# Kernel optimization log

Measured on AMD Instinct MI355X. Metric: run time of the kernel, lower is better.

Reference implementation:

```python
import math
import jax, jax.numpy as jnp
from jax import lax

D_MODEL = 1024
BATCH = 4
SEQ = 8192
DEPTH = 2
DEC_BATCH = 4
DEC_SEQ = 4096

EPS = 1e-6
RG_WIDTH = D_MODEL // 2
RG_BLOCKS = 8
RG_BLOCK_DIM = RG_WIDTH // RG_BLOCKS
RG_CONV_W = 4
RG_C = 8.0
DA_HEADS = 8
DA_HEAD_DIM = 64
DA_WIDTH = DA_HEADS * DA_HEAD_DIM
DILATED_PATTERNS = ((128, 1), (512, 4), (2048, 16))
DA_HALF_STEPS = 64
DA_BLOCK = 64
AB_IN_COLS = 2 * RG_WIDTH + 3 * DA_WIDTH
MLA_HEADS = 16
MLA_Q_RANK = 384
MLA_KV_RANK = 256
MLA_NOPE = 64
MLA_ROPE = 32
MLA_V = 64
MLA_QK = MLA_NOPE + MLA_ROPE
MLA_IN_COLS = MLA_Q_RANK + MLA_KV_RANK + MLA_ROPE
MLA_Q_BLOCK = 128
ROPE_THETA = 10000.0
FFN_HIDDEN = int(math.ceil(8 * D_MODEL / 3 / 256) * 256)
NEG_BIG = -1e30
N_AB = (DEPTH + 1) // 2
N_C = DEPTH // 2


def _rmsnorm(x, g):
    xf = x.astype(jnp.float32)
    y = xf * lax.rsqrt(jnp.mean(xf * xf, axis=-1, keepdims=True) + EPS)
    return (y * g.astype(jnp.float32)).astype(x.dtype)


def _swiglu(h, w_gate, w_up, w_down):
    return (jax.nn.silu(h @ w_gate) * (h @ w_up)) @ w_down


def _depthwise_conv(x, w):
    C = x.shape[-1]
    return lax.conv_general_dilated(
        x, w[:, None, :], window_strides=(1,), padding=[(2, 1)],
        dimension_numbers=("NWC", "WIO", "NWC"), feature_group_count=C)


def _lin_combine(c1, c2):
    a1, b1 = c1
    a2, b2 = c2
    return a1 * a2, a2 * b1 + b2


def _rglru_direction(x, w_a, b_a, w_i, b_i, lam, reverse):
    B, S, C = x.shape
    xb = x.reshape(B, S, RG_BLOCKS, RG_BLOCK_DIM)
    r = jax.nn.sigmoid(jnp.einsum("bshi,hij->bshj", xb, w_a).reshape(B, S, C) + b_a)
    gi = jax.nn.sigmoid(jnp.einsum("bshi,hij->bshj", xb, w_i).reshape(B, S, C) + b_i)
    log_a = -RG_C * r * jax.nn.softplus(-lam.astype(jnp.float32))
    a = jnp.exp(log_a)
    u = jnp.sqrt(-jnp.expm1(2.0 * log_a)) * (gi * x)
    _, h = lax.associative_scan(_lin_combine, (a, u), reverse=reverse, axis=1)
    return h


def _dilated_branch(q, k, v, dil, slopes):
    B, S, H, Dh = q.shape
    L = S // dil
    nb = -(-L // DA_BLOCK)
    Lp = nb * DA_BLOCK

    def to_res(t):
        return t.reshape(B, L, dil, H, Dh).transpose(0, 2, 1, 3, 4)

    qr = jnp.pad(to_res(q), ((0, 0), (0, 0), (0, Lp - L), (0, 0), (0, 0)))
    qr = qr.reshape(B, dil, nb, DA_BLOCK, H, Dh)

    def windows(t):
        tp = jnp.pad(to_res(t), ((0, 0), (0, 0), (DA_BLOCK, Lp - L + DA_BLOCK), (0, 0), (0, 0)))
        tp = tp.reshape(B, dil, nb + 2, DA_BLOCK, H, Dh)
        return jnp.concatenate([tp[:, :, :-2], tp[:, :, 1:-1], tp[:, :, 2:]], axis=3)

    kw = windows(k)
    vw = windows(v)
    s = jnp.einsum("bdnqhc,bdnkhc->bdnhqk", qr, kw,
                   preferred_element_type=jnp.float32) * (1.0 / math.sqrt(Dh))
    qi = jnp.arange(nb)[:, None] * DA_BLOCK + jnp.arange(DA_BLOCK)[None, :]
    kj = jnp.arange(nb)[:, None] * DA_BLOCK - DA_BLOCK + jnp.arange(3 * DA_BLOCK)[None, :]
    rel = kj[:, None, :] - qi[:, :, None]
    valid = (jnp.abs(rel) <= DA_HALF_STEPS) & (kj[:, None, :] >= 0) & (kj[:, None, :] < L)
    dist = (dil * jnp.abs(rel)).astype(jnp.float32)
    bias = -slopes[None, :, None, None] * dist[:, None, :, :]
    s = jnp.where(valid[:, None, :, :], s + bias, NEG_BIG)
    lse = jax.nn.logsumexp(s, axis=-1)
    p = jnp.exp(s - lse[..., None])
    o = jnp.einsum("bdnhqk,bdnkhc->bdnqhc", p, vw.astype(jnp.float32))
    o = o.reshape(B, dil, Lp, H, Dh)[:, :, :L].transpose(0, 2, 1, 3, 4).reshape(B, S, H, Dh)
    lse = lse.transpose(0, 1, 2, 4, 3).reshape(B, dil, Lp, H)[:, :, :L]
    lse = lse.transpose(0, 2, 1, 3).reshape(B, S, H)
    return o, lse


def _alibi_slopes(n):
    return jnp.asarray([2.0 ** (-8.0 * (h + 1) / n) for h in range(n)], dtype=jnp.float32)


def _mixer_ab(h, w_in, conv_w, conv_b, w_a, b_a, w_i, b_i, lam, w_out):
    B, S, _ = h.shape
    proj = h @ w_in
    xr, gate, q, k, v = jnp.split(proj, 5, axis=-1)
    xr = (_depthwise_conv(xr, conv_w) + conv_b).astype(jnp.float32)
    hr = (_rglru_direction(xr, w_a[0], b_a[0], w_i[0], b_i[0], lam[0], False)
          + _rglru_direction(xr, w_a[1], b_a[1], w_i[1], b_i[1], lam[1], True))
    y_rnn = jax.nn.gelu(gate.astype(jnp.float32)) * hr
    q = q.reshape(B, S, DA_HEADS, DA_HEAD_DIM)
    k = k.reshape(B, S, DA_HEADS, DA_HEAD_DIM)
    v = v.reshape(B, S, DA_HEADS, DA_HEAD_DIM)
    slopes = _alibi_slopes(DA_HEADS)
    outs, lses = [], []
    for _, dil in DILATED_PATTERNS:
        o_g, lse_g = _dilated_branch(q, k, v, dil, slopes)
        outs.append(o_g)
        lses.append(lse_g)
    wgt = jax.nn.softmax(jnp.stack(lses, axis=0), axis=0)
    o = jnp.sum(wgt[..., None] * jnp.stack(outs, axis=0), axis=0)
    y = jnp.concatenate([y_rnn, o.reshape(B, S, DA_WIDTH)], axis=-1).astype(h.dtype)
    return y @ w_out


def _rope_tables(S):
    inv_freq = 1.0 / (ROPE_THETA ** (jnp.arange(0, MLA_ROPE, 2, dtype=jnp.float32) / MLA_ROPE))
    ang = jnp.arange(S, dtype=jnp.float32)[:, None] * inv_freq[None, :]
    return jnp.cos(ang), jnp.sin(ang)


def _rope(t, cos, sin):
    t = t.astype(jnp.float32)
    t1, t2 = jnp.split(t, 2, axis=-1)
    c = cos[None, :, None, :]
    s = sin[None, :, None, :]
    return jnp.concatenate([t1 * c - t2 * s, t1 * s + t2 * c], axis=-1)


def _mixer_mla(h, w_in, q_norm, w_qb, kv_norm, w_kvb, w_out, cos, sin):
    B, S, _ = h.shape
    proj = h @ w_in
    cq = proj[..., :MLA_Q_RANK]
    ckv = proj[..., MLA_Q_RANK:MLA_Q_RANK + MLA_KV_RANK]
    k_rope = proj[..., MLA_Q_RANK + MLA_KV_RANK:]
    qh = (_rmsnorm(cq, q_norm) @ w_qb).reshape(B, S, MLA_HEADS, MLA_QK)
    kvh = (_rmsnorm(ckv, kv_norm) @ w_kvb).reshape(B, S, MLA_HEADS, MLA_NOPE + MLA_V)
    q = jnp.concatenate([qh[..., :MLA_NOPE].astype(jnp.float32),
                         _rope(qh[..., MLA_NOPE:], cos, sin)], axis=-1)
    kr = _rope(k_rope[:, :, None, :], cos, sin)
    k = jnp.concatenate([kvh[..., :MLA_NOPE].astype(jnp.float32),
                         jnp.broadcast_to(kr, (B, S, MLA_HEADS, MLA_ROPE))], axis=-1)
    v = kvh[..., MLA_NOPE:].astype(jnp.float32)
    scale = 1.0 / math.sqrt(MLA_QK)
    nq = S // MLA_Q_BLOCK
    qb = q.reshape(B, nq, MLA_Q_BLOCK, MLA_HEADS, MLA_QK).transpose(1, 0, 2, 3, 4)

    def attend(qblk):
        s = jnp.einsum("bqhc,bkhc->bhqk", qblk, k) * scale
        p = jax.nn.softmax(s, axis=-1)
        return jnp.einsum("bhqk,bkhc->bqhc", p, v)

    o = lax.map(attend, qb)
    o = o.transpose(1, 0, 2, 3, 4).reshape(B, S, MLA_HEADS * MLA_V).astype(h.dtype)
    return o @ w_out


def _trunk(x, norm_mix, norm_ffn, norm_final,
           ab_w_in, ab_conv_w, ab_conv_b, rg_w_a, rg_b_a, rg_w_i, rg_b_i, rg_lam, ab_w_out,
           mla_w_in, mla_q_norm, mla_w_qb, mla_kv_norm, mla_w_kvb, mla_w_out,
           ffn_w_gate, ffn_w_up, ffn_w_down):
    S = x.shape[1]
    cos, sin = _rope_tables(S)
    for layer in range(DEPTH):
        h = _rmsnorm(x, norm_mix[layer])
        j = layer // 2
        if layer % 2 == 0:
            y = _mixer_ab(h, ab_w_in[j], ab_conv_w[j], ab_conv_b[j], rg_w_a[j], rg_b_a[j],
                          rg_w_i[j], rg_b_i[j], rg_lam[j], ab_w_out[j])
        else:
            y = _mixer_mla(h, mla_w_in[j], mla_q_norm[j], mla_w_qb[j], mla_kv_norm[j],
                           mla_w_kvb[j], mla_w_out[j], cos, sin)
        x = x + y
        h = _rmsnorm(x, norm_ffn[layer])
        x = x + _swiglu(h, ffn_w_gate[layer], ffn_w_up[layer], ffn_w_down[layer])
    return _rmsnorm(x, norm_final)


def setup_inputs(seed: int = 0) -> dict:
    key = jax.random.key(seed)
    ks = jax.random.split(key, 32)
    f32 = jnp.float32

    def w(k, shape, fan_in, gain=1.0):
        return jax.random.normal(k, shape, f32) * (gain * fan_in ** -0.5)

    def gain(k, shape):
        return 1.0 + 0.02 * jax.random.normal(k, shape, f32)

    def bias(k, shape):
        return 0.02 * jax.random.normal(k, shape, f32)

    a0 = jax.random.uniform(ks[12], (N_AB, 2, RG_WIDTH), f32, 0.9, 0.999)
    return {
        "x_prompt": jax.random.normal(ks[0], (BATCH, SEQ, D_MODEL), f32),
        "x_sample": jax.random.normal(ks[1], (DEC_BATCH, DEC_SEQ, D_MODEL), f32),
        "norm_mix": gain(ks[2], (DEPTH, D_MODEL)),
        "norm_ffn": gain(ks[3], (DEPTH, D_MODEL)),
        "norm_final": gain(ks[4], (D_MODEL,)),
        "ab_w_in": w(ks[5], (N_AB, D_MODEL, AB_IN_COLS), D_MODEL),
        "ab_conv_w": w(ks[6], (N_AB, RG_CONV_W, RG_WIDTH), RG_CONV_W),
        "ab_conv_b": bias(ks[7], (N_AB, RG_WIDTH)),
        "rg_w_a": w(ks[8], (N_AB, 2, RG_BLOCKS, RG_BLOCK_DIM, RG_BLOCK_DIM), RG_BLOCK_DIM),
        "rg_b_a": bias(ks[9], (N_AB, 2, RG_WIDTH)),
        "rg_w_i": w(ks[10], (N_AB, 2, RG_BLOCKS, RG_BLOCK_DIM, RG_BLOCK_DIM), RG_BLOCK_DIM),
        "rg_b_i": bias(ks[11], (N_AB, 2, RG_WIDTH)),
        "rg_lam": jnp.log(a0) - jnp.log1p(-a0),
        "ab_w_out": w(ks[13], (N_AB, RG_WIDTH + DA_WIDTH, D_MODEL), RG_WIDTH + DA_WIDTH, 0.5),
        "mla_w_in": w(ks[14], (N_C, D_MODEL, MLA_IN_COLS), D_MODEL),
        "mla_q_norm": gain(ks[15], (N_C, MLA_Q_RANK)),
        "mla_w_qb": w(ks[16], (N_C, MLA_Q_RANK, MLA_HEADS * MLA_QK), MLA_Q_RANK),
        "mla_kv_norm": gain(ks[17], (N_C, MLA_KV_RANK)),
        "mla_w_kvb": w(ks[18], (N_C, MLA_KV_RANK, MLA_HEADS * (MLA_NOPE + MLA_V)), MLA_KV_RANK),
        "mla_w_out": w(ks[19], (N_C, MLA_HEADS * MLA_V, D_MODEL), MLA_HEADS * MLA_V, 0.5),
        "ffn_w_gate": w(ks[20], (DEPTH, D_MODEL, FFN_HIDDEN), D_MODEL),
        "ffn_w_up": w(ks[21], (DEPTH, D_MODEL, FFN_HIDDEN), D_MODEL),
        "ffn_w_down": w(ks[22], (DEPTH, FFN_HIDDEN, D_MODEL), FFN_HIDDEN, 0.5),
    }


def reference(x_prompt, x_sample, norm_mix, norm_ffn, norm_final,
              ab_w_in, ab_conv_w, ab_conv_b, rg_w_a, rg_b_a, rg_w_i, rg_b_i, rg_lam, ab_w_out,
              mla_w_in, mla_q_norm, mla_w_qb, mla_kv_norm, mla_w_kvb, mla_w_out,
              ffn_w_gate, ffn_w_up, ffn_w_down):
    params = (norm_mix, norm_ffn, norm_final,
              ab_w_in, ab_conv_w, ab_conv_b, rg_w_a, rg_b_a, rg_w_i, rg_b_i, rg_lam, ab_w_out,
              mla_w_in, mla_q_norm, mla_w_qb, mla_kv_norm, mla_w_kvb, mla_w_out,
              ffn_w_gate, ffn_w_up, ffn_w_down)
    y_prompt = _trunk(x_prompt, *params)
    y_sample = _trunk(x_sample, *params)
    return (y_prompt, y_sample)
```

## Files before the change

kernel.hip:

```cpp
#include <hip/hip_runtime.h>
#include <hip/hip_cooperative_groups.h>
#include <cstdint>
#include <cstdio>
namespace cg = cooperative_groups;

#ifndef SINGLE_LAUNCH
#define SINGLE_LAUNCH 1
#endif

typedef unsigned short u16;
typedef short bf16x8 __attribute__((ext_vector_type(8)));
typedef short s16x4 __attribute__((ext_vector_type(4)));
typedef float f32x16 __attribute__((ext_vector_type(16)));
typedef float f32x4 __attribute__((ext_vector_type(4)));
typedef float f32x2 __attribute__((ext_vector_type(2)));
typedef unsigned u32x4 __attribute__((ext_vector_type(4)));
typedef unsigned u32x2 __attribute__((ext_vector_type(2)));
typedef __bf16 bf2_t __attribute__((ext_vector_type(2)));
#define DI __device__ __forceinline__
#define VT ((int)(threadIdx.x & 255))
#define MFMA32(a, b, c) __builtin_amdgcn_mfma_f32_32x32x16_bf16((a), (b), (c), 0, 0, 0)

constexpr int M_TOT = 49152, M_P = 32768, DM = 1024, FH = 2816;
constexpr float LOG2E = 1.4426950408889634f;
// ... 24 lines not shown
constexpr size_t OFF_P2 = 150 * MiB;
constexpr size_t OFF_Q = 150 * MiB;
constexpr size_t OFF_KV = 294 * MiB;
constexpr size_t OFF_Y = 390 * MiB;
constexpr size_t OFF_CARRY = 486 * MiB;
constexpr size_t OFF_BAR = 489 * MiB;
constexpr size_t WS_NEED = 490 * MiB;

struct Params {
  const float* xin0; const float* xin1;
  const float* norm_mix; const float* norm_ffn; const float* norm_final;
  const float* ab_w_in; const float* conv_w; const float* conv_b;
  const float* w_a; const float* b_a; const float* w_i; const float* b_i; const float* lam; const float* ab_w_out;
  const float* mla_w_in; const float* q_norm; const float* w_qb; const float* kv_norm; const float* w_kvb; const float* mla_w_out;
  const float* w_gate; const float* w_up; const float* w_down;
  float* out; char* ws;
};

DI float bf2f(u16 v) { return __uint_as_float(((unsigned)v) << 16); }
DI float bfs2f(short v) { return __uint_as_float(((unsigned)(u16)v) << 16); }
DI unsigned pk2(float lo, float hi) { f32x2 v = {lo, hi}; bf2_t r = __builtin_convertvector(v, bf2_t); return __builtin_bit_cast(unsigned, r); }
DI u16 f2bf(float a) { return (u16)(pk2(a, 0.f) & 0xffffu); }
DI int crow(int r, int hi) { return (r & 3) + 8 * (r >> 2) + 4 * hi; }
DI float sigmoidf_(float x) { return 1.f / (1.f + __expf(-x)); }
DI float pl32_max(float v) { auto rr = __builtin_amdgcn_permlane32_swap(__float_as_uint(v), __float_as_uint(v), false, false); return fmaxf(__uint_as_float(rr[0]), __uint_as_float(rr[1])); }
DI float pl32_sum(float v) { auto rr = __builtin_amdgcn_permlane32_swap(__float_as_uint(v), __float_as_uint(v), false, false); return __uint_as_float(rr[0]) + __uint_as_float(rr[1]); }
DI s16x4 tr_read(unsigned addr) { s16x4 r; asm volatile("ds_read_b64_tr_b16 %0, %1" : "=&v"(r) : "v"(addr) : "memory"); return r; }
#define LGKM0() do { asm volatile("s_waitcnt lgkmcnt(0)" ::: "memory"); __builtin_amdgcn_sched_barrier(0); } while (0)
DI bf16x8 cat4(s16x4 l, s16x4 h) { return (bf16x8){l[0], l[1], l[2], l[3], h[0], h[1], h[2], h[3]}; }
DI bf16x8 pack8(const f32x16& x, int s) {
  u32x4 w = {pk2(x[8 * s + 0], x[8 * s + 1]), pk2(x[8 * s + 2], x[8 * s + 3]), pk2(x[8 * s + 4], x[8 * s + 5]), pk2(x[8 * s + 6], x[8 * s + 7])};
  return __builtin_bit_cast(bf16x8, w);
}
DI void row_info(int m, int& seq_lo, int& S) { if (m < M_P) { seq_lo = m & ~8191; S = 8192; } else { seq_lo = M_P + ((m - M_P) & ~4095); S = 4096; } }

DI void tr_job(const float* __restrict__ src, int K, int N, u16* __restrict__ dst, int mode, float* tile, int bid, int nb, int& rot) {
  const int tk = K >> 6, tn = (N + 63) >> 6, nt = tk * tn;
  const int tx = VT & 63, ty = VT >> 6;
  const int t0 = (bid + nb - rot) % nb, nit = (nt + nb - 1) / nb;
  for (int i = 0; i < nit; ++i) {
    const int t = t0 + i * nb; const bool act = t < nt;
    const int k0 = (t / tn) << 6, n0 = (t % tn) << 6;
    __syncthreads();
    if (act) {
#pragma unroll 4
      for (int r = 0; r < 16; ++r) { const int kk = ty + 4 * r, n = n0 + tx; tile[kk * 65 + tx] = n < N ? src[(size_t)(k0 + kk) * N + n] : 0.f; }
    }
    __syncthreads();
    if (act) {
#pragma unroll 4
// ... 148 lines not shown
          outb[(size_t)(mrow + i * 32 + crow(reg, hi)) * ldo + col] = f2bf(g0 * sigmoidf_(g0) * u0);
        }
    }
  }
}

template <bool FINAL>
DI void rg_phase(const Params& p, char* lds, int bid, int nb) {
  const int tid = VT, lane = tid & 63, wid = tid >> 6, r32 = lane & 31, hi = lane >> 5;
  u16* xcb = (u16*)lds;
  float* A0 = (float*)(lds + 9216);
  float* U0 = (float*)(lds + 9216 + 16384);
  float* A1 = (float*)(lds + 9216 + 32768);
  float* U1 = (float*)(lds + 9216 + 49152);
  u16* raw = (u16*)A1;
  const u16* PROJ = (const u16*)(p.ws + OFF_PROJ);
  const u16* WG = (const u16*)(p.ws + WT_GATES);
  float* SUM = (float*)(p.ws + OFF_SUM);
  const float* CARRY = (const float*)(p.ws + OFF_CARRY);
  u16* Y = (u16*)(p.ws + OFF_Y);
  const int NIT = 768 * 8, nit = (NIT + nb - 1) / nb;
  const int mt = wid >> 1, nt = wid & 1;
  int cb_loaded = -1;
  bf16x8 bfr[2][2][4];
  float w0 = 0.f, w1 = 0.f, w2 = 0.f, w3 = 0.f, cbias = 0.f, bav[2] = {0.f, 0.f}, biv[2] = {0.f, 0.f}, spv[2] = {0.f, 0.f};
  u32x4 rr[3], rg[2], rrn[3], rgn[2];
  auto load_item = [&](int it, u32x4 (&xr)[3], u32x4 (&xg)[2]) {
    const int gc = it >> 3, cb = it & 7, m0 = gc * 64;
    int seq_lo, S; row_info(m0, seq_lo, S); const int seq_hi = seq_lo + S;
#pragma unroll
    for (int i = 0; i < 3; ++i) {
      const int c = tid + 256 * i, row = c >> 3, ch8 = c & 7, m = m0 - 2 + row;
      xr[i] = (c < 536 && m >= seq_lo && m < seq_hi) ? *(const u32x4*)(PROJ + (size_t)m * 2560 + cb * 64 + ch8 * 8) : (u32x4){0u, 0u, 0u, 0u};
    }
    if (FINAL) {
#pragma unroll
      for (int i = 0; i < 2; ++i) { const int c = tid + 256 * i, row = c >> 3, ch8 = c & 7; xg[i] = *(const u32x4*)(PROJ + (size_t)(m0 + row) * 2560 + 512 + cb * 64 + ch8 * 8); }
    }
  };
  { const int it = bid < NIT ? bid : NIT - 1; load_item(it, rr, rg); }
  for (int k = 0; k < nit; ++k) {
    const int it0 = bid + k * nb, it = it0 < NIT ? it0 : NIT - 1;
    const int gc = it >> 3, cb = it & 7, m0 = gc * 64;
    if (cb != cb_loaded) {
      cb_loaded = cb;
#pragma unroll
      for (int dir = 0; dir < 2; ++dir)
#pragma unroll
        for (int g = 0; g < 2; ++g)
#pragma unroll
          for (int ks = 0; ks < 4; ++ks)
            bfr[dir][g][ks] = *(const bf16x8*)(WG + (size_t)((dir * 2 + g) * 8 + cb) * 4096 + (nt * 32 + r32) * 64 + ks * 16 + 8 * hi);
      const int cc = cb * 64 + (tid & 63);
      w0 = p.conv_w[cc]; w1 = p.conv_w[512 + cc]; w2 = p.conv_w[1024 + cc]; w3 = p.conv_w[1536 + cc]; cbias = p.conv_b[cc];
      const int cg_ = cb * 64 + nt * 32 + r32;
#pragma unroll
      for (int dir = 0; dir < 2; ++dir) { bav[dir] = p.b_a[dir * 512 + cg_]; biv[dir] = p.b_i[dir * 512 + cg_]; spv[dir] = log1pf(__expf(-p.lam[dir * 512 + cg_])); }
    }
    __syncthreads();
#pragma unroll
    for (int i = 0; i < 3; ++i) { const int c = tid + 256 * i; if (c < 536) *(u32x4*)(raw + c * 8) = rr[i]; }
    { const int itn0 = bid + (k + 1) * nb, itn = itn0 < NIT ? itn0 : NIT - 1; load_item(itn, rrn, rgn); }
    __syncthreads();
    {
      const int ch = tid & 63, t0 = (tid >> 6) * 16;
      float xm2 = bf2f(raw[(t0) * 64 + ch]), xm1 = bf2f(raw[(t0 + 1) * 64 + ch]), x0 = bf2f(raw[(t0 + 2) * 64 + ch]);
#pragma unroll
      for (int t = t0; t < t0 + 16; ++t) {
        const float xp1 = bf2f(raw[(t + 3) * 64 + ch]);
        xcb[t * 72 + ch] = f2bf(w0 * xm2 + w1 * xm1 + w2 * x0 + w3 * xp1 + cbias);
        xm2 = xm1; xm1 = x0; x0 = xp1;
      }
    }
    __syncthreads();
    {
      bf16x8 af[4];
#pragma unroll
      for (int ks = 0; ks < 4; ++ks) af[ks] = *(const bf16x8*)(xcb + (mt * 32 + r32) * 72 + ks * 16 + 8 * hi);
      const int ch = nt * 32 + r32;
      float xc[16];
#pragma unroll
      for (int reg = 0; reg < 16; ++reg) xc[reg] = bf2f(xcb[(mt * 32 + crow(reg, hi)) * 72 + ch]);
#pragma unroll
      for (int dir = 0; dir < 2; ++dir) {
        f32x16 aa = {}, ai = {};
#pragma unroll
        for (int ks = 0; ks < 4; ++ks) { aa = MFMA32(af[ks], bfr[dir][0][ks], aa); ai = MFMA32(af[ks], bfr[dir][1][ks], ai); }
        float* Ab = dir == 0 ? A0 : A1; float* Ub = dir == 0 ? U0 : U1;
#pragma unroll
        for (int reg = 0; reg < 16; ++reg) {
          const int tok = mt * 32 + crow(reg, hi);
          const float r = sigmoidf_(aa[reg] + bav[dir]), gi = sigmoidf_(ai[reg] + biv[dir]);
          const float la = -8.f * r * spv[dir], a = __expf(la);
          const float mult = sqrtf(fmaxf(0.f, 1.f - __expf(2.f * la)));
          Ab[tok * 64 + ch] = a; Ub[tok * 64 + ch] = mult * gi * xc[reg];
        }
      }
    }
    __syncthreads();
    if (wid < 2) {
      const int dir = wid, ch = lane, c = cb * 64 + ch;
      float* Ab = dir == 0 ? A0 : A1; float* Ub = dir == 0 ? U0 : U1;
      if (!FINAL) {
        float h = 0.f, P = 1.f;
#pragma unroll 16
        for (int kk = 0; kk < 64; ++kk) { const int t = dir == 0 ? kk : 63 - kk; const float a = Ab[t * 64 + ch], u = Ub[t * 64 + ch]; h = a * h + u; P *= a; }
        SUM[(size_t)((gc * 2 + dir) * 2 + 0) * 512 + c] = P; SUM[(size_t)((gc * 2 + dir) * 2 + 1) * 512 + c] = h;
      } else {
        float h = CARRY[(size_t)(gc * 2 + dir) * 512 + c];
#pragma unroll 16
        for (int kk = 0; kk < 64; ++kk) { const int t = dir == 0 ? kk : 63 - kk; const float a = Ab[t * 64 + ch], u = Ub[t * 64 + ch]; h = a * h + u; Ub[t * 64 + ch] = h; }
      }
    }
    if (FINAL) {
      __syncthreads();
#pragma unroll
      for (int i = 0; i < 2; ++i) {
// ... 65 lines not shown
    bf16x8 kf[4]; u32x4 vr[4];
    { int d, u0; dil_tile_info(0, m0, d, u0);
      const int ur = min(max(u0 + d * r32, seq_lo), seq_hi - 1);
#pragma unroll
      for (int ks = 0; ks < 4; ++ks) kf[ks] = *(const bf16x8*)(kbase + (size_t)ur * 2560 + ks * 16);
#pragma unroll
      for (int i = 0; i < 4; ++i) { const int uv = min(max(u0 + d * (vrow + 8 * i), seq_lo), seq_hi - 1); vr[i] = *(const u32x4*)(vbaseg + (size_t)uv * 2560); } }
#pragma unroll 1
    for (int ti = 0; ti < 33; ++ti) {
      int d, u0; dil_tile_info(ti, m0, d, u0);
#pragma unroll
      for (int i = 0; i < 4; ++i) *(u32x4*)(Vl + (vrow + 8 * i) * 96 + vch * 8) = vr[i];
      f32x16 pt = {};
#pragma unroll
      for (int ks = 0; ks < 4; ++ks) pt = MFMA32(kf[ks], qf[ks], pt);
      if (ti + 1 < 33) {
        int dn, un; dil_tile_info(ti + 1, m0, dn, un);
        const int ur = min(max(un + dn * r32, seq_lo), seq_hi - 1);
#pragma unroll
        for (int ks = 0; ks < 4; ++ks) kf[ks] = *(const bf16x8*)(kbase + (size_t)ur * 2560 + ks * 16);
#pragma unroll
        for (int i = 0; i < 4; ++i) { const int uv = min(max(un + dn * (vrow + 8 * i), seq_lo), seq_hi - 1); vr[i] = *(const u32x4*)(vbaseg + (size_t)uv * 2560); }
      }
      const s16x4 l00 = tr_read(trb), h00 = tr_read(trb + 8 * 192), l01 = tr_read(trb + 64), h01 = tr_read(trb + 8 * 192 + 64);
      const s16x4 l10 = tr_read(trb + 16 * 192), h10 = tr_read(trb + 24 * 192), l11 = tr_read(trb + 16 * 192 + 64), h11 = tr_read(trb + 24 * 192 + 64);
      const int du0 = u0 - mq + d * 4 * hi, lim = 64 * d;
      float pmax = -INFINITY;
#pragma unroll
      for (int reg = 0; reg < 16; ++reg) {
        const int du = du0 + d * ((reg & 3) + 8 * (reg >> 2)), u = mq + du, ad = du < 0 ? -du : du;
        const bool valid = (ad <= lim) && (u >= seq_lo) && (u < seq_hi);
        const float tv = valid ? (pt[reg] * c1 - slope2 * (float)ad) : -INFINITY;
        pt[reg] = tv; pmax = fmaxf(pmax, tv);
      }
      pmax = pl32_max(pmax);
      if (__any(pmax > m_run)) {
        const float mn = fmaxf(m_run, pmax), alpha = __builtin_amdgcn_exp2f(m_run - mn);
        m_run = mn; l_run *= alpha;
#pragma unroll
        for (int reg = 0; reg < 16; ++reg) { o0[reg] *= alpha; o1[reg] *= alpha; }
      }
      float ps = 0.f;
#pragma unroll
      for (int reg = 0; reg < 16; ++reg) { pt[reg] = __builtin_amdgcn_exp2f(pt[reg] - m_run); ps += pt[reg]; }
      ps = pl32_sum(ps);
      l_run += ps;
      const bf16x8 pb0 = pack8(pt, 0), pb1 = pack8(pt, 1);
      LGKM0();
// ... 20 lines not shown
    const u16* src = P2 + (size_t)m * 768;
    float q[6], kv[4]; float sq = 0.f, skv = 0.f;
#pragma unroll
    for (int i = 0; i < 6; ++i) { q[i] = bf2f(src[i * 64 + lane]); sq += q[i] * q[i]; }
#pragma unroll
    for (int i = 0; i < 4; ++i) { kv[i] = bf2f(src[384 + i * 64 + lane]); skv += kv[i] * kv[i]; }
#pragma unroll
    for (int o = 32; o > 0; o >>= 1) { sq += __shfl_xor(sq, o); skv += __shfl_xor(skv, o); }
    const float rq = rsqrtf(sq * (1.f / 384.f) + 1e-6f), rkv = rsqrtf(skv * (1.f / 256.f) + 1e-6f);
#pragma unroll
    for (int i = 0; i < 6; ++i) CQN[(size_t)m * 384 + i * 64 + lane] = f2bf(q[i] * rq * p.q_norm[i * 64 + lane]);
#pragma unroll
    for (int i = 0; i < 4; ++i) CKVN[(size_t)m * 256 + i * 64 + lane] = f2bf(kv[i] * rkv * p.kv_norm[i * 64 + lane]);
    if (lane < 16) {
      const int pos = m < M_P ? (m & 8191) : ((m - M_P) & 4095);
      const float t1 = bf2f(src[640 + lane]), t2 = bf2f(src[656 + lane]);
      const float c = ct[pos * 16 + lane], s = st[pos * 16 + lane];
      KR[(size_t)m * 32 + lane] = f2bf(t1 * c - t2 * s); KR[(size_t)m * 32 + 16 + lane] = f2bf(t1 * s + t2 * c);
    }
  }
}

constexpr int KP = 104, VP = 96;
DI void mla_unit(const Params& p, char* lds, int seqbase, int S, int h, int qb) {
  const int tid = VT, lane = tid & 63, wid = tid >> 6, r32 = lane & 31, hi = lane >> 5;
  u16* Kl = (u16*)lds;
  u16* Vl = (u16*)(lds + 2 * 64 * KP * 2);
  const unsigned vbase = (unsigned)(uintptr_t)Vl;
  const int li = lane & 15, tq = li >> 2, tp = li & 3, g1 = (lane >> 4) & 1;
  const unsigned trb = vbase + (4 * hi + tq) * (VP * 2) + (16 * g1 + 4 * tp) * 2;
  const u16* Q = (const u16*)(p.ws + OFF_Q); const u16* KV = (const u16*)(p.ws + OFF_KV); const u16* KR = (const u16*)(p.ws + OFF_KR);
  u16* O = (u16*)(p.ws + OFF_O);
  const float* ct = (const float*)(p.ws + OFF_COS); const float* st = (const float*)(p.ws + OFF_SIN);
  const int pos = qb * 128 + wid * 32 + r32, qrow = seqbase + pos;
  bf16x8 qf[6];
#pragma unroll
  for (int d0 = 0; d0 < 6; ++d0) qf[d0] = *(const bf16x8*)(Q + (size_t)qrow * 1536 + h * 96 + d0 * 16 + 8 * hi);
  const float C = 0.10206207261596577f * LOG2E;
#pragma unroll
  for (int j = 0; j < 8; ++j) {
    const float c = ct[pos * 16 + 8 * hi + j], s = st[pos * 16 + 8 * hi + j];
    const float t1 = bfs2f(qf[4][j]), t2 = bfs2f(qf[5][j]);
    qf[4][j] = (short)f2bf((t1 * c - t2 * s) * C); qf[5][j] = (short)f2bf((t1 * s + t2 * c) * C);
  }
#pragma unroll
  for (int d0 = 0; d0 < 4; ++d0)
#pragma unroll
    for (int j = 0; j < 8; ++j) qf[d0][j] = (short)f2bf(bfs2f(qf[d0][j]) * C);
  const u16* ksrc[3]; int kdst[3];
#pragma unroll
  for (int i = 0; i < 3; ++i) {
    const int idx = tid + 256 * i, row = idx / 12, c = idx - row * 12;
    ksrc[i] = c < 8 ? KV + (size_t)(seqbase + row) * 2048 + h * 128 + c * 8 : KR + (size_t)(seqbase + row) * 32 + (c - 8) * 8;
    kdst[i] = row * KP + c * 8;
  }
  const int kstride[3] = {0, 0, 0}; (void)kstride;
  const int vrow = tid >> 3, vc = tid & 7;
  const u16* vsrc = KV + (size_t)(seqbase + vrow) * 2048 + h * 128 + 64 + vc * 8;
  const int vdst = vrow * VP + vc * 8;
  size_t kadv[3];
#pragma unroll
  for (int i = 0; i < 3; ++i) { const int idx = tid + 256 * i, row = idx / 12, c = idx - row * 12; (void)row; kadv[i] = c < 8 ? (size_t)64 * 2048 : (size_t)64 * 32; }
  float l_run = 0.f; f32x16 o0 = {}, o1 = {}, negm = {};
  const int nkt = S >> 6;
  u32x4 rk[3], rv[2];
#pragma unroll
  for (int i = 0; i < 3; ++i) rk[i] = *(const u32x4*)(ksrc[i]);
  rv[0] = *(const u32x4*)(vsrc); rv[1] = *(const u32x4*)(vsrc + (size_t)32 * 2048);
#pragma unroll
  for (int i = 0; i < 3; ++i) *(u32x4*)(Kl + kdst[i]) = rk[i];
  *(u32x4*)(Vl + vdst) = rv[0]; *(u32x4*)(Vl + vdst + 32 * VP) = rv[1];
  __syncthreads();
#pragma unroll 1
  for (int kt = 0; kt < nkt; ++kt) {
    const int cur = kt & 1;
    if (kt + 1 < nkt) {
#pragma unroll
      for (int i = 0; i < 3; ++i) rk[i] = *(const u32x4*)(ksrc[i] + (size_t)(kt + 1) * kadv[i]);
      rv[0] = *(const u32x4*)(vsrc + (size_t)(kt + 1) * 64 * 2048); rv[1] = *(const u32x4*)(vsrc + (size_t)(kt + 1) * 64 * 2048 + (size_t)32 * 2048);
    }
    const u16* kl = Kl + cur * 64 * KP + r32 * KP + 8 * hi;
    f32x16 p0, p1;
    { const bf16x8 k0 = *(const bf16x8*)(kl), k1 = *(const bf16x8*)(kl + 32 * KP);
      p0 = MFMA32(k0, qf[0], negm); p1 = MFMA32(k1, qf[0], negm); }
#pragma unroll
    for (int d0 = 1; d0 < 6; ++d0) {
      const bf16x8 k0 = *(const bf16x8*)(kl + d0 * 16), k1 = *(const bf16x8*)(kl + 32 * KP + d0 * 16);
      p0 = MFMA32(k0, qf[d0], p0); p1 = MFMA32(k1, qf[d0], p1);
    }
    const unsigned tb = trb + cur * (64 * VP * 2), tc = tb + 64;
    const s16x4 a0 = tr_read(tb), b0 = tr_read(tb + 8 * VP * 2), a1 = tr_read(tb + 16 * VP * 2), b1 = tr_read(tb + 24 * VP * 2);
    const s16x4 a2 = tr_read(tb + 32 * VP * 2), b2 = tr_read(tb + 40 * VP * 2), a3 = tr_read(tb + 48 * VP * 2), b3 = tr_read(tb + 56 * VP * 2);
    const s16x4 c0 = tr_read(tc), d0_ = tr_read(tc + 8 * VP * 2), c1 = tr_read(tc + 16 * VP * 2), d1 = tr_read(tc + 24 * VP * 2);
    const s16x4 c2 = tr_read(tc + 32 * VP * 2), d2 = tr_read(tc + 40 * VP * 2), c3 = tr_read(tc + 48 * VP * 2), d3 = tr_read(tc + 56 * VP * 2);
    float pmax = fmaxf(p0[0], p1[0]);
#pragma unroll
    for (int r = 1; r < 16; ++r) pmax = fmaxf(pmax, fmaxf(p0[r], p1[r]));
    pmax = pl32_max(pmax);
    if (kt == 0 || __any(pmax > 8.f)) {
      const float delta = kt == 0 ? pmax : fmaxf(pmax, 0.f);
      const float alpha = kt == 0 ? 1.f : __builtin_amdgcn_exp2f(-delta);
#pragma unroll
      for (int r = 0; r < 16; ++r) { negm[r] -= delta; p0[r] -= delta; p1[r] -= delta; o0[r] *= alpha; o1[r] *= alpha; }
      l_run *= alpha;
    }
    float ps = 0.f;
#pragma unroll
    for (int r = 0; r < 16; ++r) { p0[r] = __builtin_amdgcn_exp2f(p0[r]); p1[r] = __builtin_amdgcn_exp2f(p1[r]); ps += p0[r] + p1[r]; }
    ps = pl32_sum(ps);
    l_run += ps;
    const bf16x8 pb0 = pack8(p0, 0), pb1 = pack8(p0, 1), pb2 = pack8(p1, 0), pb3 = pack8(p1, 1);
    LGKM0();
    o0 = MFMA32(cat4(a0, b0), pb0, o0); o1 = MFMA32(cat4(c0, d0_), pb0, o1);
    o0 = MFMA32(cat4(a1, b1), pb1, o0); o1 = MFMA32(cat4(c1, d1), pb1, o1);
    o0 = MFMA32(cat4(a2, b2), pb2, o0); o1 = MFMA32(cat4(c2, d2), pb2, o1);
    o0 = MFMA32(cat4(a3, b3), pb3, o0); o1 = MFMA32(cat4(c3, d3), pb3, o1);
    if (kt + 1 < nkt) {
      u16* kd = Kl + (cur ^ 1) * 64 * KP; u16* vd = Vl + (cur ^ 1) * 64 * VP;
#pragma unroll
      for (int i = 0; i < 3; ++i) *(u32x4*)(kd + kdst[i]) = rk[i];
      *(u32x4*)(vd + vdst) = rv[0]; *(u32x4*)(vd + vdst + 32 * VP) = rv[1];
    }
    __syncthreads();
  }
  const float inv = 1.f / l_run;
  u16* oo = O + (size_t)qrow * 1024 + h * 64 + 4 * hi;
#pragma unroll
  for (int g = 0; g < 4; ++g) {
    u32x2 w0 = {pk2(o0[4 * g] * inv, o0[4 * g + 1] * inv), pk2(o0[4 * g + 2] * inv, o0[4 * g + 3] * inv)};
    u32x2 w1 = {pk2(o1[4 * g] * inv, o1[4 * g + 1] * inv), pk2(o1[4 * g + 2] * inv, o1[4 * g + 3] * inv)};
    *(u32x2*)(oo + 8 * g) = w0; *(u32x2*)(oo + 32 + 8 * g) = w1;
  }
}

DI void mla_attn_phase(const Params& p, char* lds, int xcd, int j, int nper) {
  for (int lu0 = j; lu0 - j < 8 * 64; lu0 += nper) { const int lu = lu0 < 8 * 64 ? lu0 : 8 * 64 - 1; const int bh = (lu >> 6) * 8 + xcd, qb = lu & 63; mla_unit(p, lds, (bh >> 4) * 8192, 8192, bh & 15, qb); }
  for (int lu0 = j; lu0 - j < 8 * 32; lu0 += nper) { const int lu = lu0 < 8 * 32 ? lu0 : 8 * 32 - 1; const int bh = (lu >> 5) * 8 + xcd, qb = lu & 31; mla_unit(p, lds, M_P + (bh >> 4) * 4096, 4096, bh & 15, qb); }
}

#define XB_TMO      128
#define XB_XCNT(j)  (256  + 64 * (j))
#define XB_XSUB(j)  (1280 + 64 * (j))
#define XB_XGEN(j)  (2304 + 64 * (j))
#define XB_TOP      3328
#define XB_TOPGEN   3392
#define XCD_BAR_WORDS 3456
#define XB_SPIN_CAP (1u << 20)
#define LAS __attribute__((address_space(3)))
DI unsigned xb_ld(unsigned* p) { return __hip_atomic_load(p, __ATOMIC_RELAXED, __HIP_MEMORY_SCOPE_AGENT); }
DI unsigned xb_add(unsigned* p, unsigned v) { return __hip_atomic_fetch_add(p, v, __ATOMIC_RELAXED, __HIP_MEMORY_SCOPE_AGENT); }
DI unsigned xb_xcc_id() { return (unsigned)__builtin_amdgcn_s_getreg((3 << 11) | 20) & 0xFu; }
#define XB_SPIN(cond, bar) do { unsigned _sp = 0; while (cond) { __builtin_amdgcn_s_sleep(1); \
    if ((++_sp & 255u) == 0u) { if (xb_ld(&(bar)[XB_TMO])) break; if (_sp > XB_SPIN_CAP) { atomicAdd(&(bar)[XB_TMO], 1u); break; } } } } while (0)
struct XcdBarrier { unsigned* bar; unsigned x; volatile LAS unsigned* st; };
DI XcdBarrier xcd_barrier_post(unsigned* bar, volatile LAS unsigned* st) {
  XcdBarrier b; b.bar = bar; b.x = xb_xcc_id(); b.st = st;
  if (threadIdx.x == 0) (void)xb_add(&bar[XB_XCNT(b.x)], 1u);
  return b;
}
DI void xcd_barrier_complete(unsigned* bar, unsigned x, unsigned& nloc, unsigned& nx) {
// ... 19 lines not shown
    if (nloc == 0u) { xcd_barrier_complete(bar, b.x, nloc, nx); b.st[0] = nloc; b.st[1] = nx; }
    const unsigned old = xb_add(&bar[XB_XSUB(b.x)], 1u);
    const unsigned gen = old / nloc;
    if (old + 1u == (gen + 1u) * nloc) {
      __builtin_amdgcn_fence(__ATOMIC_RELEASE, "agent");
      asm volatile("s_waitcnt vmcnt(0)" ::: "memory");
      const unsigned og = xb_add(&bar[XB_TOP], 1u);
      const unsigned tg = og / nx;
      if (og + 1u == (tg + 1u) * nx) xb_add(&bar[XB_TOPGEN], 1u);
      else XB_SPIN(xb_ld(&bar[XB_TOPGEN]) == tg, bar);
      __builtin_amdgcn_fence(__ATOMIC_ACQUIRE, "agent");
      xb_add(&bar[XB_XGEN(b.x)], 1u);
      asm volatile("s_waitcnt vmcnt(0)" ::: "memory");
    } else {
      XB_SPIN(xb_ld(&bar[XB_XGEN(b.x)]) == gen, bar);
      __builtin_amdgcn_fence(__ATOMIC_ACQUIRE, "agent");
      asm volatile("s_waitcnt vmcnt(0)" ::: "memory");
    }
  }
  __syncthreads();
}

constexpr int N_PHASES = 19;
constexpr int HALF_LDS = 74752;
constexpr int LDS_BYTES = 2 * HALF_LDS;
__global__ void __launch_bounds__(512, 2) mega(Params p, int ph_lo, int ph_hi) {
  __shared__ __attribute__((aligned(16))) char lds_all[LDS_BYTES];
  const int rbid = blockIdx.x, rnb = gridDim.x;
  const int half = __builtin_amdgcn_readfirstlane((int)(threadIdx.x >> 8));
  const int bid = rbid * 2 + half, nb = rnb * 2;
  char* lds = lds_all + half * HALF_LDS;
  const int gw = bid * 4 + __builtin_amdgcn_readfirstlane(VT >> 6), nw = nb * 4;
  char* ws = p.ws;
  float* out1 = p.out + (size_t)M_P * DM;
  __shared__ uint4 xb_words;
  if (threadIdx.x == 0) xb_words = make_uint4(0u, 0u, 0u, 0u);
  __syncthreads();
  XcdBarrier xb; xb.bar = (unsigned*)(ws + OFF_BAR); xb.x = 0; xb.st = (volatile LAS unsigned*)&xb_words;
  if (ph_hi - ph_lo > 1) xb = xcd_barrier_post((unsigned*)(ws + OFF_BAR), (volatile LAS unsigned*)&xb_words);
  if (ph_lo < 0) cg::this_grid().sync();
#ifndef DUP_MASK
#define DUP_MASK 0
#endif
#define PHASE(k, ...) do { if (ph_lo <= (k) && (k) < ph_hi) { __VA_ARGS__ if ((DUP_MASK >> (k)) & 1) { xcd_barrier(xb); __VA_ARGS__ } } if (ph_lo <= (k) && (k) + 1 < ph_hi) xcd_barrier(xb); } while (0)
  PHASE(0, prep_phase(p, lds, bid, nb););
  PHASE(1, gemm_phase<EPI_BF16>((const u16*)(ws + OFF_H), 1024, (const u16*)(ws + WT_ABIN), 1024, 2560, (u16*)(ws + OFF_PROJ), 2560, nullptr, nullptr, nullptr, lds_all, rbid, rnb););
  PHASE(2, rg_phase<false>(p, lds, bid, nb); __syncthreads(); dilated_phase(p, lds, gw, nw););
  PHASE(3, rg_carry_phase(p, bid, nb););
  PHASE(4, rg_phase<true>(p, lds, bid, nb););
  PHASE(5, gemm_phase<EPI_RESID>((const u16*)(ws + OFF_Y), 1024, (const u16*)(ws + WT_ABOUT), 1024, 1024, nullptr, 0, p.xin0, p.xin1, p.out, lds_all, rbid, rnb););
  PHASE(6, rmsnorm_phase(p.out, out1, p.norm_ffn, (u16*)(ws + OFF_H), nullptr, gw, nw););
  PHASE(7, gemm_phase<EPI_SWIGLU>((const u16*)(ws + OFF_H), 1024, (const u16*)(ws + WT_GU0), 1024, 5632, (u16*)(ws + OFF_ACT), FH, nullptr, nullptr, nullptr, lds_all, rbid, rnb););
  PHASE(8, gemm_phase<EPI_RESID>((const u16*)(ws + OFF_ACT), FH, (const u16*)(ws + WT_DOWN0), FH, 1024, nullptr, 0, p.out, out1, p.out, lds_all, rbid, rnb););
  PHASE(9, rmsnorm_phase(p.out, out1, p.norm_mix + 1024, (u16*)(ws + OFF_H), nullptr, gw, nw););
  PHASE(10, gemm_phase<EPI_BF16>((const u16*)(ws + OFF_H), 1024, (const u16*)(ws + WT_MLAIN), 1024, 768, (u16*)(ws + OFF_P2), 768, nullptr, nullptr, nullptr, lds_all, rbid, rnb););
  PHASE(11, mla_norm_phase(p, gw, nw););
  PHASE(12, gemm_phase<EPI_BF16>((const u16*)(ws + OFF_CQN), 384, (const u16*)(ws + WT_QB), 384, 1536, (u16*)(ws + OFF_Q), 1536, nullptr, nullptr, nullptr, lds_all, rbid, rnb); gemm_phase<EPI_BF16>((const u16*)(ws + OFF_CKVN), 256, (const u16*)(ws + WT_KVB), 256, 2048, (u16*)(ws + OFF_KV), 2048, nullptr, nullptr, nullptr, lds_all, rbid, rnb););
  PHASE(13, mla_attn_phase(p, lds, rbid & 7, (rbid >> 3) * 2 + half, (rnb >> 3) * 2););
  PHASE(14, gemm_phase<EPI_RESID>((const u16*)(ws + OFF_O), 1024, (const u16*)(ws + WT_MLAOUT), 1024, 1024, nullptr, 0, p.out, out1, p.out, lds_all, rbid, rnb););
  PHASE(15, rmsnorm_phase(p.out, out1, p.norm_ffn + 1024, (u16*)(ws + OFF_H), nullptr, gw, nw););
  PHASE(16, gemm_phase<EPI_SWIGLU>((const u16*)(ws + OFF_H), 1024, (const u16*)(ws + WT_GU1), 1024, 5632, (u16*)(ws + OFF_ACT), FH, nullptr, nullptr, nullptr, lds_all, rbid, rnb););
  PHASE(17, gemm_phase<EPI_RESID>((const u16*)(ws + OFF_ACT), FH, (const u16*)(ws + WT_DOWN1), FH, 1024, nullptr, 0, p.out, out1, p.out, lds_all, rbid, rnb););
  PHASE(18, rmsnorm_phase(p.out, out1, p.norm_final, nullptr, p.out, gw, nw););
#undef PHASE
}

extern "C" void kernel_launch(void* const* d_in, const int* in_sizes, int n_in, void* d_out, int out_size, void* d_ws, size_t ws_size, hipStream_t stream) {
  static int grid_blocks = 0;
  if (!grid_blocks) {
    int dev = 0, cus = 0, per_cu = 0;
    hipGetDevice(&dev);
    hipDeviceGetAttribute(&cus, hipDeviceAttributeMultiprocessorCount, dev);
    hipOccupancyMaxActiveBlocksPerMultiprocessor(&per_cu, mega, 512, 0);
    if (per_cu > 1) per_cu = 1;
    if (per_cu < 1) per_cu = 1;
    grid_blocks = cus * per_cu;
  }
  if (n_in != 23 || ws_size < WS_NEED) { fprintf(stderr, "kernel_launch: bad inputs n_in=%d ws=%zu\n", n_in, ws_size); return; }
  Params p{};
  p.xin0 = (const float*)d_in[0]; p.xin1 = (const float*)d_in[1];
  p.norm_mix = (const float*)d_in[2]; p.norm_ffn = (const float*)d_in[3]; p.norm_final = (const float*)d_in[4];
// ... 18 lines not shown
```

Measured before the change: 7.073 ms.

## Triple-buffer MLA K/V tiles, stagger barriers by half, and cheapen RG-LRU math

The MLA attention loop moves from double to triple buffering of K/V tiles in LDS, with a prefetch distance of two tiles. The two half-groups of waves now place their barrier at different points in the iteration so their MFMA and softmax work can interleave, and HALF_LDS grows to hold the third buffer. The RG-LRU gate math uses exp2, rcp and sqrt intrinsics and computes a*a in place of a second exp. Gate weights are read inside the loop instead of being held in registers, to lower register pressure. Transpose LDS reads use immediate offsets, and the running max uses med3 to lower instruction count.

New measurement: 6.800 ms. -3.9%, faster.

```diff
diff --git a/kernel.hip b/kernel.hip
--- a/kernel.hip
+++ b/kernel.hip
@@ -70,10 +70,12 @@
 DI unsigned pk2(float lo, float hi) { f32x2 v = {lo, hi}; bf2_t r = __builtin_convertvector(v, bf2_t); return __builtin_bit_cast(unsigned, r); }
 DI u16 f2bf(float a) { return (u16)(pk2(a, 0.f) & 0xffffu); }
 DI int crow(int r, int hi) { return (r & 3) + 8 * (r >> 2) + 4 * hi; }
-DI float sigmoidf_(float x) { return 1.f / (1.f + __expf(-x)); }
+DI float sigmoidf_(float x) { return __builtin_amdgcn_rcpf(1.f + __builtin_amdgcn_exp2f(-1.4426950408889634f * x)); }
 DI float pl32_max(float v) { auto rr = __builtin_amdgcn_permlane32_swap(__float_as_uint(v), __float_as_uint(v), false, false); return fmaxf(__uint_as_float(rr[0]), __uint_as_float(rr[1])); }
 DI float pl32_sum(float v) { auto rr = __builtin_amdgcn_permlane32_swap(__float_as_uint(v), __float_as_uint(v), false, false); return __uint_as_float(rr[0]) + __uint_as_float(rr[1]); }
 DI s16x4 tr_read(unsigned addr) { s16x4 r; asm volatile("ds_read_b64_tr_b16 %0, %1" : "=&v"(r) : "v"(addr) : "memory"); return r; }
+template <int OFF> DI s16x4 tr_read_o(unsigned addr) { s16x4 r; asm volatile("ds_read_b64_tr_b16 %0, %1 offset:%2" : "=&v"(r) : "v"(addr), "i"(OFF) : "memory"); return r; }
+DI float max_nn(float a, float b) { return __builtin_amdgcn_fmed3f(a, b, __builtin_inff()); }
 #define LGKM0() do { asm volatile("s_waitcnt lgkmcnt(0)" ::: "memory"); __builtin_amdgcn_sched_barrier(0); } while (0)
 DI bf16x8 cat4(s16x4 l, s16x4 h) { return (bf16x8){l[0], l[1], l[2], l[3], h[0], h[1], h[2], h[3]}; }
 DI bf16x8 pack8(const f32x16& x, int s) {
@@ -268,7 +270,6 @@
   const int NIT = 768 * 8, nit = (NIT + nb - 1) / nb;
   const int mt = wid >> 1, nt = wid & 1;
   int cb_loaded = -1;
-  bf16x8 bfr[2][2][4];
   float w0 = 0.f, w1 = 0.f, w2 = 0.f, w3 = 0.f, cbias = 0.f, bav[2] = {0.f, 0.f}, biv[2] = {0.f, 0.f}, spv[2] = {0.f, 0.f};
   u32x4 rr[3], rg[2], rrn[3], rgn[2];
   auto load_item = [&](int it, u32x4 (&xr)[3], u32x4 (&xg)[2]) {
@@ -290,13 +291,6 @@
     const int gc = it >> 3, cb = it & 7, m0 = gc * 64;
     if (cb != cb_loaded) {
       cb_loaded = cb;
-#pragma unroll
-      for (int dir = 0; dir < 2; ++dir)
-#pragma unroll
-        for (int g = 0; g < 2; ++g)
-#pragma unroll
-          for (int ks = 0; ks < 4; ++ks)
-            bfr[dir][g][ks] = *(const bf16x8*)(WG + (size_t)((dir * 2 + g) * 8 + cb) * 4096 + (nt * 32 + r32) * 64 + ks * 16 + 8 * hi);
       const int cc = cb * 64 + (tid & 63);
       w0 = p.conv_w[cc]; w1 = p.conv_w[512 + cc]; w2 = p.conv_w[1024 + cc]; w3 = p.conv_w[1536 + cc]; cbias = p.conv_b[cc];
       const int cg_ = cb * 64 + nt * 32 + r32;
@@ -330,15 +324,17 @@
 #pragma unroll
       for (int dir = 0; dir < 2; ++dir) {
         f32x16 aa = {}, ai = {};
-#pragma unroll
-        for (int ks = 0; ks < 4; ++ks) { aa = MFMA32(af[ks], bfr[dir][0][ks], aa); ai = MFMA32(af[ks], bfr[dir][1][ks], ai); }
+        const u16* wga = WG + (size_t)((dir * 2 + 0) * 8 + cb) * 4096 + (nt * 32 + r32) * 64 + 8 * hi;
+        const u16* wgi = WG + (size_t)((dir * 2 + 1) * 8 + cb) * 4096 + (nt * 32 + r32) * 64 + 8 * hi;
+#pragma unroll
+        for (int ks = 0; ks < 4; ++ks) { const bf16x8 ba = *(const bf16x8*)(wga + ks * 16), bi = *(const bf16x8*)(wgi + ks * 16); aa = MFMA32(af[ks], ba, aa); ai = MFMA32(af[ks], bi, ai); }
         float* Ab = dir == 0 ? A0 : A1; float* Ub = dir == 0 ? U0 : U1;
 #pragma unroll
         for (int reg = 0; reg < 16; ++reg) {
           const int tok = mt * 32 + crow(reg, hi);
           const float r = sigmoidf_(aa[reg] + bav[dir]), gi = sigmoidf_(ai[reg] + biv[dir]);
-          const float la = -8.f * r * spv[dir], a = __expf(la);
-          const float mult = sqrtf(fmaxf(0.f, 1.f - __expf(2.f * la)));
+          const float la2 = -8.f * 1.4426950408889634f * r * spv[dir], a = __builtin_amdgcn_exp2f(la2);
+          const float mult = __builtin_amdgcn_sqrtf(fmaxf(0.f, 1.f - a * a));
           Ab[tok * 64 + ch] = a; Ub[tok * 64 + ch] = mult * gi * xc[reg];
         }
       }
@@ -450,8 +446,8 @@
 #pragma unroll
         for (int i = 0; i < 4; ++i) { const int uv = min(max(un + dn * (vrow + 8 * i), seq_lo), seq_hi - 1); vr[i] = *(const u32x4*)(vbaseg + (size_t)uv * 2560); }
       }
-      const s16x4 l00 = tr_read(trb), h00 = tr_read(trb + 8 * 192), l01 = tr_read(trb + 64), h01 = tr_read(trb + 8 * 192 + 64);
-      const s16x4 l10 = tr_read(trb + 16 * 192), h10 = tr_read(trb + 24 * 192), l11 = tr_read(trb + 16 * 192 + 64), h11 = tr_read(trb + 24 * 192 + 64);
+      const s16x4 l00 = tr_read_o<0>(trb), h00 = tr_read_o<8 * 192>(trb), l01 = tr_read_o<64>(trb), h01 = tr_read_o<8 * 192 + 64>(trb);
+      const s16x4 l10 = tr_read_o<16 * 192>(trb), h10 = tr_read_o<24 * 192>(trb), l11 = tr_read_o<16 * 192 + 64>(trb), h11 = tr_read_o<24 * 192 + 64>(trb);
       const int du0 = u0 - mq + d * 4 * hi, lim = 64 * d;
       float pmax = -INFINITY;
 #pragma unroll
@@ -518,10 +514,10 @@
 }
 
 constexpr int KP = 104, VP = 96;
-DI void mla_unit(const Params& p, char* lds, int seqbase, int S, int h, int qb) {
+DI void mla_unit(const Params& p, char* lds, int seqbase, int S, int h, int qb, int half) {
   const int tid = VT, lane = tid & 63, wid = tid >> 6, r32 = lane & 31, hi = lane >> 5;
   u16* Kl = (u16*)lds;
-  u16* Vl = (u16*)(lds + 2 * 64 * KP * 2);
+  u16* Vl = (u16*)(lds + 3 * 64 * KP * 2);
   const unsigned vbase = (unsigned)(uintptr_t)Vl;
   const int li = lane & 15, tq = li >> 2, tp = li & 3, g1 = (lane >> 4) & 1;
   const unsigned trb = vbase + (4 * hi + tq) * (VP * 2) + (16 * g1 + 4 * tp) * 2;
@@ -560,21 +556,17 @@
   float l_run = 0.f; f32x16 o0 = {}, o1 = {}, negm = {};
   const int nkt = S >> 6;
   u32x4 rk[3], rv[2];
-#pragma unroll
-  for (int i = 0; i < 3; ++i) rk[i] = *(const u32x4*)(ksrc[i]);
-  rv[0] = *(const u32x4*)(vsrc); rv[1] = *(const u32x4*)(vsrc + (size_t)32 * 2048);
-#pragma unroll
-  for (int i = 0; i < 3; ++i) *(u32x4*)(Kl + kdst[i]) = rk[i];
-  *(u32x4*)(Vl + vdst) = rv[0]; *(u32x4*)(Vl + vdst + 32 * VP) = rv[1];
+#define MLA_GLOAD(T) do { _Pragma("unroll") for (int i = 0; i < 3; ++i) rk[i] = *(const u32x4*)(ksrc[i] + (size_t)(T) * kadv[i]); \
+    rv[0] = *(const u32x4*)(vsrc + (size_t)(T) * 64 * 2048); rv[1] = *(const u32x4*)(vsrc + (size_t)(T) * 64 * 2048 + (size_t)32 * 2048); } while (0)
+#define MLA_LSTORE(B) do { u16* kd = Kl + (B) * 64 * KP; u16* vd = Vl + (B) * 64 * VP; _Pragma("unroll") for (int i = 0; i < 3; ++i) *(u32x4*)(kd + kdst[i]) = rk[i]; \
+    *(u32x4*)(vd + vdst) = rv[0]; *(u32x4*)(vd + vdst + 32 * VP) = rv[1]; } while (0)
+  MLA_GLOAD(0); MLA_LSTORE(0);
+  MLA_GLOAD(1); MLA_LSTORE(1);
   __syncthreads();
+  int cur = 0, nx2 = 2;
 #pragma unroll 1
   for (int kt = 0; kt < nkt; ++kt) {
-    const int cur = kt & 1;
-    if (kt + 1 < nkt) {
-#pragma unroll
-      for (int i = 0; i < 3; ++i) rk[i] = *(const u32x4*)(ksrc[i] + (size_t)(kt + 1) * kadv[i]);
-      rv[0] = *(const u32x4*)(vsrc + (size_t)(kt + 1) * 64 * 2048); rv[1] = *(const u32x4*)(vsrc + (size_t)(kt + 1) * 64 * 2048 + (size_t)32 * 2048);
-    }
+    if (kt + 2 < nkt) MLA_GLOAD(kt + 2);
     const u16* kl = Kl + cur * 64 * KP + r32 * KP + 8 * hi;
     f32x16 p0, p1;
     { const bf16x8 k0 = *(const bf16x8*)(kl), k1 = *(const bf16x8*)(kl + 32 * KP);
@@ -584,14 +576,16 @@
       const bf16x8 k0 = *(const bf16x8*)(kl + d0 * 16), k1 = *(const bf16x8*)(kl + 32 * KP + d0 * 16);
       p0 = MFMA32(k0, qf[d0], p0); p1 = MFMA32(k1, qf[d0], p1);
     }
-    const unsigned tb = trb + cur * (64 * VP * 2), tc = tb + 64;
-    const s16x4 a0 = tr_read(tb), b0 = tr_read(tb + 8 * VP * 2), a1 = tr_read(tb + 16 * VP * 2), b1 = tr_read(tb + 24 * VP * 2);
-    const s16x4 a2 = tr_read(tb + 32 * VP * 2), b2 = tr_read(tb + 40 * VP * 2), a3 = tr_read(tb + 48 * VP * 2), b3 = tr_read(tb + 56 * VP * 2);
-    const s16x4 c0 = tr_read(tc), d0_ = tr_read(tc + 8 * VP * 2), c1 = tr_read(tc + 16 * VP * 2), d1 = tr_read(tc + 24 * VP * 2);
-    const s16x4 c2 = tr_read(tc + 32 * VP * 2), d2 = tr_read(tc + 40 * VP * 2), c3 = tr_read(tc + 48 * VP * 2), d3 = tr_read(tc + 56 * VP * 2);
-    float pmax = fmaxf(p0[0], p1[0]);
-#pragma unroll
-    for (int r = 1; r < 16; ++r) pmax = fmaxf(pmax, fmaxf(p0[r], p1[r]));
+    const unsigned tb = trb + cur * (64 * VP * 2);
+    constexpr int R8 = 8 * VP * 2;
+    const s16x4 a0 = tr_read_o<0>(tb), b0 = tr_read_o<R8>(tb), a1 = tr_read_o<2 * R8>(tb), b1 = tr_read_o<3 * R8>(tb);
+    const s16x4 a2 = tr_read_o<4 * R8>(tb), b2 = tr_read_o<5 * R8>(tb), a3 = tr_read_o<6 * R8>(tb), b3 = tr_read_o<7 * R8>(tb);
+    const s16x4 c0 = tr_read_o<64>(tb), d0_ = tr_read_o<R8 + 64>(tb), c1 = tr_read_o<2 * R8 + 64>(tb), d1 = tr_read_o<3 * R8 + 64>(tb);
+    const s16x4 c2 = tr_read_o<4 * R8 + 64>(tb), d2 = tr_read_o<5 * R8 + 64>(tb), c3 = tr_read_o<6 * R8 + 64>(tb), d3 = tr_read_o<7 * R8 + 64>(tb);
+    if (half == 1) __syncthreads();
+    float pmax = max_nn(p0[0], p1[0]);
+#pragma unroll
+    for (int r = 1; r < 16; ++r) pmax = max_nn(pmax, max_nn(p0[r], p1[r]));
     pmax = pl32_max(pmax);
     if (kt == 0 || __any(pmax > 8.f)) {
       const float delta = kt == 0 ? pmax : fmaxf(pmax, 0.f);
@@ -611,14 +605,13 @@
     o0 = MFMA32(cat4(a1, b1), pb1, o0); o1 = MFMA32(cat4(c1, d1), pb1, o1);
     o0 = MFMA32(cat4(a2, b2), pb2, o0); o1 = MFMA32(cat4(c2, d2), pb2, o1);
     o0 = MFMA32(cat4(a3, b3), pb3, o0); o1 = MFMA32(cat4(c3, d3), pb3, o1);
-    if (kt + 1 < nkt) {
-      u16* kd = Kl + (cur ^ 1) * 64 * KP; u16* vd = Vl + (cur ^ 1) * 64 * VP;
-#pragma unroll
-      for (int i = 0; i < 3; ++i) *(u32x4*)(kd + kdst[i]) = rk[i];
-      *(u32x4*)(vd + vdst) = rv[0]; *(u32x4*)(vd + vdst + 32 * VP) = rv[1];
-    }
-    __syncthreads();
-  }
+    if (half == 0) __syncthreads();
+    if (kt + 2 < nkt) MLA_LSTORE(nx2);
+    cur = cur == 2 ? 0 : cur + 1; nx2 = nx2 == 2 ? 0 : nx2 + 1;
+  }
+  __syncthreads();
+#undef MLA_GLOAD
+#undef MLA_LSTORE
   const float inv = 1.f / l_run;
   u16* oo = O + (size_t)qrow * 1024 + h * 64 + 4 * hi;
 #pragma unroll
@@ -629,9 +622,9 @@
   }
 }
 
-DI void mla_attn_phase(const Params& p, char* lds, int xcd, int j, int nper) {
-  for (int lu0 = j; lu0 - j < 8 * 64; lu0 += nper) { const int lu = lu0 < 8 * 64 ? lu0 : 8 * 64 - 1; const int bh = (lu >> 6) * 8 + xcd, qb = lu & 63; mla_unit(p, lds, (bh >> 4) * 8192, 8192, bh & 15, qb); }
-  for (int lu0 = j; lu0 - j < 8 * 32; lu0 += nper) { const int lu = lu0 < 8 * 32 ? lu0 : 8 * 32 - 1; const int bh = (lu >> 5) * 8 + xcd, qb = lu & 31; mla_unit(p, lds, M_P + (bh >> 4) * 4096, 4096, bh & 15, qb); }
+DI void mla_attn_phase(const Params& p, char* lds, int xcd, int j, int nper, int half) {
+  for (int lu0 = j; lu0 - j < 8 * 64; lu0 += nper) { const int lu = lu0 < 8 * 64 ? lu0 : 8 * 64 - 1; const int bh = (lu >> 6) * 8 + xcd, qb = lu & 63; mla_unit(p, lds, (bh >> 4) * 8192, 8192, bh & 15, qb, half); }
+  for (int lu0 = j; lu0 - j < 8 * 32; lu0 += nper) { const int lu = lu0 < 8 * 32 ? lu0 : 8 * 32 - 1; const int bh = (lu >> 5) * 8 + xcd, qb = lu & 31; mla_unit(p, lds, M_P + (bh >> 4) * 4096, 4096, bh & 15, qb, half); }
 }
 
 #define XB_TMO      128
@@ -697,7 +690,7 @@
 }
 
 constexpr int N_PHASES = 19;
-constexpr int HALF_LDS = 74752;
+constexpr int HALF_LDS = 76800;
 constexpr int LDS_BYTES = 2 * HALF_LDS;
 __global__ void __launch_bounds__(512, 2) mega(Params p, int ph_lo, int ph_hi) {
   __shared__ __attribute__((aligned(16))) char lds_all[LDS_BYTES];
@@ -731,7 +724,7 @@
   PHASE(10, gemm_phase<EPI_BF16>((const u16*)(ws + OFF_H), 1024, (const u16*)(ws + WT_MLAIN), 1024, 768, (u16*)(ws + OFF_P2), 768, nullptr, nullptr, nullptr, lds_all, rbid, rnb););
   PHASE(11, mla_norm_phase(p, gw, nw););
   PHASE(12, gemm_phase<EPI_BF16>((const u16*)(ws + OFF_CQN), 384, (const u16*)(ws + WT_QB), 384, 1536, (u16*)(ws + OFF_Q), 1536, nullptr, nullptr, nullptr, lds_all, rbid, rnb); gemm_phase<EPI_BF16>((const u16*)(ws + OFF_CKVN), 256, (const u16*)(ws + WT_KVB), 256, 2048, (u16*)(ws + OFF_KV), 2048, nullptr, nullptr, nullptr, lds_all, rbid, rnb););
-  PHASE(13, mla_attn_phase(p, lds, rbid & 7, (rbid >> 3) * 2 + half, (rnb >> 3) * 2););
+  PHASE(13, mla_attn_phase(p, lds, rbid & 7, (rbid >> 3) * 2 + half, (rnb >> 3) * 2, half););
   PHASE(14, gemm_phase<EPI_RESID>((const u16*)(ws + OFF_O), 1024, (const u16*)(ws + WT_MLAOUT), 1024, 1024, nullptr, 0, p.out, out1, p.out, lds_all, rbid, rnb););
   PHASE(15, rmsnorm_phase(p.out, out1, p.norm_ffn + 1024, (u16*)(ws + OFF_H), nullptr, gw, nw););
   PHASE(16, gemm_phase<EPI_SWIGLU>((const u16*)(ws + OFF_H), 1024, (const u16*)(ws + WT_GU1), 1024, 5632, (u16*)(ws + OFF_ACT), FH, nullptr, nullptr, nullptr, lds_all, rbid, rnb););
```
